# Optimization experiments

Measured on AMD Instinct MI355X. Metric: run time of the kernel, lower is better.

The kernel has to match this reference:

```python
"""Hybrid diffusion / flow-matching backbone over latent tokens with a context prefix.

Inputs:
  x     (BATCH, SEQ, D_MODEL)      noisy latent tokens on a GRID_W-wide grid (row = t // GRID_W, col = t % GRID_W)
  c     (BATCH, D_MODEL)           per-sample conditioning vector (timestep + pooled condition)
  ctx   (BATCH, CTX_LEN, D_MODEL)  context tokens (un-noised prefix, same trunk weights)
  c_ctx (D_MODEL,)                 learned constant conditioning vector for the context tokens
  plus all per-layer parameters (stacked over layers of the same type).
Output:
  (BATCH, SEQ, D_MODEL) latent residual stream after DEPTH layers.

Layer pattern: even layers = [GQA with 2-D axial rotary | bidirectional RG-LRU] as parallel head groups
(one combined input projection, concatenated outputs, one output projection); odd layers = chunked
gMLP spatial gating; every layer is followed by a squared-ReLU MLP. Sandwich RMSNorm + adaLN
shift/scale/gate around every sub-layer.
"""
import jax, jax.numpy as jnp
from jax import lax


D_MODEL = 2048
BATCH = 4
SEQ = 4096
DEPTH = 2

GRID_W = 64
CTX_LEN = 256
N_HEADS = 8
N_KV_HEADS = 2
HEAD_DIM = 128
ATTN_W = N_HEADS * HEAD_DIM
KV_W = N_KV_HEADS * HEAD_DIM
Q_BLOCK = 128
ROPE_THETA = 10000.0
ROPE_PAIRS = HEAD_DIM // 4
D_RNN = 1024
RNN_BLOCKS = 8
RNN_BLOCK_W = D_RNN // RNN_BLOCKS
CONV_W = 4
RG_C = 8.0
AR_IN = ATTN_W + 2 * KV_W + 2 * D_RNN
AR_OUT = ATTN_W + D_RNN
D_GM = 2048
GM_GROUPS = 16
GM_GROUP_W = D_GM // GM_GROUPS
CHUNK = 128
D_FF = 4 * D_MODEL
EPS = 1e-6
N_EVEN = (DEPTH + 1) // 2
N_ODD = DEPTH // 2


def rms_norm(x, g):
    xf = x.astype(jnp.float32)
    y = xf * lax.rsqrt(jnp.mean(xf * xf, axis=-1, keepdims=True) + EPS)
    return (y * g.astype(jnp.float32)).astype(x.dtype)


def layer_norm(x, g, b):
    xf = x.astype(jnp.float32)
    mu = jnp.mean(xf, axis=-1, keepdims=True)
    xc = xf - mu
    y = xc * lax.rsqrt(jnp.mean(xc * xc, axis=-1, keepdims=True) + EPS)
    return (y * g.astype(jnp.float32) + b.astype(jnp.float32)).astype(x.dtype)


def modulate(h, shift, scale):
    return h * (1 + scale) + shift


def axial_angles(n):
    rows = n // GRID_W
    r_idx, c_idx = jnp.meshgrid(jnp.arange(rows), jnp.arange(GRID_W), indexing='ij')
    r_idx = r_idx.reshape(-1).astype(jnp.float32)
    c_idx = c_idx.reshape(-1).astype(jnp.float32)
    freqs = ROPE_THETA ** (-jnp.arange(ROPE_PAIRS, dtype=jnp.float32) / ROPE_PAIRS)
    return r_idx[:, None] * freqs, c_idx[:, None] * freqs


def rope_1d(x, ang):
    x1, x2 = jnp.split(x.astype(jnp.float32), 2, axis=-1)
    cos = jnp.cos(ang)[None, :, None, :]
    sin = jnp.sin(ang)[None, :, None, :]
    return jnp.concatenate([x1 * cos - x2 * sin, x2 * cos + x1 * sin], axis=-1)


def rope_2d(x, ang_row, ang_col):
    half = HEAD_DIM // 2
    out = jnp.concatenate([rope_1d(x[..., :half], ang_row), rope_1d(x[..., half:], ang_col)], axis=-1)
    return out.astype(x.dtype)


def gqa_attend(q, k, v):
    bsz, n = q.shape[0], q.shape[1]
    nb = n // Q_BLOCK
    groups = N_HEADS // N_KV_HEADS
    scale = HEAD_DIM ** -0.5
    qb = q.reshape(bsz, nb, Q_BLOCK, N_KV_HEADS, groups, HEAD_DIM).transpose(1, 0, 2, 3, 4, 5)

    def one_block(qi):
        s = jnp.einsum('bqkgd,btkd->bkgqt', qi, k).astype(jnp.float32) * scale
        p = jax.nn.softmax(s, axis=-1).astype(v.dtype)
        return jnp.einsum('bkgqt,btkd->bqkgd', p, v)

    o = lax.map(one_block, qb)
    return o.transpose(1, 0, 2, 3, 4, 5).reshape(bsz, n, N_HEADS * HEAD_DIM)


def centred_dwconv(x, w, b):
    n = x.shape[1]
    left = CONV_W // 2
    xp = jnp.pad(x, ((0, 0), (left, CONV_W - 1 - left), (0, 0)))
    y = b
    for j in range(CONV_W):
        y = y + xp[:, j:j + n] * w[j]
    return y


def block_diag(x, w, b):
    xb = x.reshape(x.shape[0], x.shape[1], RNN_BLOCKS, RNN_BLOCK_W)
    return jnp.einsum('bsnc,ncd->bsnd', xb, w).reshape(x.shape) + b


def rglru_direction(x, wa, ba, wx, bx, lam, h0, reverse):
    r = jax.nn.sigmoid(block_diag(x, wa, ba).astype(jnp.float32))
    i = jax.nn.sigmoid(block_diag(x, wx, bx).astype(jnp.float32))
    log_a = -RG_C * r * jax.nn.softplus(-lam.astype(jnp.float32))
    a = jnp.exp(log_a)
    b = jnp.sqrt(-jnp.expm1(2.0 * log_a)) * (i * x.astype(jnp.float32))

    def combine(lhs, rhs):
        return (lhs[0] * rhs[0], rhs[0] * lhs[1] + rhs[1])

    a_cum, h = lax.associative_scan(combine, (a, b), reverse=reverse, axis=1)
    h = h + a_cum * h0[:, None, :]
    final = h[:, 0] if reverse else h[:, -1]
    return h, final


def mix_attn_rglru(hl, hc, w_in, q_g, k_g, conv_w, conv_b, wa, ba, wx, bx, lam, w_out, need_ctx):
    s1 = ATTN_W
    s2 = s1 + KV_W
    s3 = s2 + KV_W
    s4 = s3 + D_RNN

    def project(h):
        bsz, n = h.shape[0], h.shape[1]
        q, k, v, xr, gr = jnp.split(h @ w_in, [s1, s2, s3, s4], axis=-1)
        q = rms_norm(q.reshape(bsz, n, N_HEADS, HEAD_DIM), q_g)
        k = rms_norm(k.reshape(bsz, n, N_KV_HEADS, HEAD_DIM), k_g)
        v = v.reshape(bsz, n, N_KV_HEADS, HEAD_DIM)
        xr = centred_dwconv(xr, conv_w, conv_b)
        return q, k, v, xr, gr

    ql, kl, vl, xl, gl = project(hl)
    qc, kc, vc, xc, gc = project(hc)

    ang_r, ang_c = axial_angles(hl.shape[1])
    ql = rope_2d(ql, ang_r, ang_c)
    kl = rope_2d(kl, ang_r, ang_c)
    k_all = jnp.concatenate([kc, kl], axis=1)
    v_all = jnp.concatenate([vc, vl], axis=1)
    attn_l = gqa_attend(ql, k_all, v_all)

    zeros = jnp.zeros((hc.shape[0], D_RNN), jnp.float32)
    hcf, fin_f = rglru_direction(xc, wa[0], ba[0], wx[0], bx[0], lam[0], zeros, False)
    hcb, fin_b = rglru_direction(xc, wa[1], ba[1], wx[1], bx[1], lam[1], zeros, True)
    hlf, _ = rglru_direction(xl, wa[0], ba[0], wx[0], bx[0], lam[0], fin_f, False)
    hlb, _ = rglru_direction(xl, wa[1], ba[1], wx[1], bx[1], lam[1], fin_b, True)
    rnn_l = ((hlf + hlb) * jax.nn.gelu(gl.astype(jnp.float32))).astype(hl.dtype)
    out_l = jnp.concatenate([attn_l, rnn_l], axis=-1) @ w_out

    out_c = None
    if need_ctx:
        attn_c = gqa_attend(qc, kc, vc)
        rnn_c = ((hcf + hcb) * jax.nn.gelu(gc.astype(jnp.float32))).astype(hc.dtype)
        out_c = jnp.concatenate([attn_c, rnn_c], axis=-1) @ w_out
    return out_l, out_c


def chunk_gmlp(h, w_in, b_in, v_g, v_b, w_sp, b_sp, w_out):
    bsz, n = h.shape[0], h.shape[1]
    z = jax.nn.gelu(h @ w_in + b_in)
    u, v = jnp.split(z, 2, axis=-1)
    v = layer_norm(v, v_g, v_b)
    v = v.reshape(bsz, n // CHUNK, CHUNK, GM_GROUPS, GM_GROUP_W)
    sv = jnp.einsum('gpq,bcqgd->bcpgd', w_sp, v) + b_sp.T[None, None, :, :, None]
    return (u * sv.reshape(bsz, n, D_GM)) @ w_out


def sq_relu_mlp(h, w1, w2):
    return jnp.square(jax.nn.relu(h @ w1)) @ w2


def setup_inputs(seed: int = 0) -> dict:
    key = jax.random.key(seed)
    ks = jax.random.split(key, 32)
    f32 = jnp.float32
    D = D_MODEL

    def nrm(k, shape, scale):
        return jax.random.normal(k, shape, f32) * scale

    lam_u = jax.random.uniform(ks[20], (N_EVEN, 2, D_RNN), f32, 0.9, 0.999)
    a0 = lam_u ** (1.0 / RG_C)
    return {
        'x': nrm(ks[0], (BATCH, SEQ, D), 1.0),
        'c': nrm(ks[1], (BATCH, D), 1.0),
        'ctx': nrm(ks[2], (BATCH, CTX_LEN, D), 1.0),
        'c_ctx': nrm(ks[3], (D,), 1.0),
        'w_mod': nrm(ks[4], (DEPTH, D, 6 * D), 0.5 * D ** -0.5),
        'b_mod': nrm(ks[5], (DEPTH, 6 * D), 0.02),
        'norm_g': 1.0 + nrm(ks[6], (DEPTH, 4, D), 0.02),
        'w_ff_in': nrm(ks[7], (DEPTH, D, D_FF), D ** -0.5),
        'w_ff_out': nrm(ks[8], (DEPTH, D_FF, D), D_FF ** -0.5),
        'ar_w_in': nrm(ks[9], (N_EVEN, D, AR_IN), D ** -0.5),
        'ar_q_g': 1.0 + nrm(ks[10], (N_EVEN, HEAD_DIM), 0.02),
        'ar_k_g': 1.0 + nrm(ks[11], (N_EVEN, HEAD_DIM), 0.02),
        'ar_conv_w': nrm(ks[12], (N_EVEN, CONV_W, D_RNN), CONV_W ** -0.5),
        'ar_conv_b': nrm(ks[13], (N_EVEN, D_RNN), 0.02),
        'ar_wa': nrm(ks[14], (N_EVEN, 2, RNN_BLOCKS, RNN_BLOCK_W, RNN_BLOCK_W), RNN_BLOCK_W ** -0.5),
        'ar_ba': nrm(ks[15], (N_EVEN, 2, D_RNN), 0.02),
        'ar_wx': nrm(ks[16], (N_EVEN, 2, RNN_BLOCKS, RNN_BLOCK_W, RNN_BLOCK_W), RNN_BLOCK_W ** -0.5),
        'ar_bx': nrm(ks[17], (N_EVEN, 2, D_RNN), 0.02),
        'ar_lambda': jnp.log(a0) - jnp.log1p(-a0),
        'ar_w_out': nrm(ks[18], (N_EVEN, AR_OUT, D), AR_OUT ** -0.5),
        'gm_w_in': nrm(ks[19], (N_ODD, D, 2 * D_GM), D ** -0.5),
        'gm_b_in': nrm(ks[21], (N_ODD, 2 * D_GM), 0.02),
        'gm_v_g': 1.0 + nrm(ks[22], (N_ODD, D_GM), 0.02),
        'gm_v_b': nrm(ks[23], (N_ODD, D_GM), 0.02),
        'gm_w_sp': nrm(ks[24], (N_ODD, GM_GROUPS, CHUNK, CHUNK), CHUNK ** -0.5),
        'gm_b_sp': 1.0 + nrm(ks[25], (N_ODD, GM_GROUPS, CHUNK), 0.02),
        'gm_w_out': nrm(ks[26], (N_ODD, D_GM, D), D_GM ** -0.5),
    }


def reference(x, c, ctx, c_ctx, w_mod, b_mod, norm_g, w_ff_in, w_ff_out, ar_w_in, ar_q_g, ar_k_g, ar_conv_w, ar_conv_b, ar_wa, ar_ba, ar_wx, ar_bx, ar_lambda, ar_w_out, gm_w_in, gm_b_in, gm_v_g, gm_v_b, gm_w_sp, gm_b_sp, gm_w_out):
    xl, xc = x, ctx
    s_c = jax.nn.silu(c)
    s_ctx = jax.nn.silu(c_ctx)
    for i in range(DEPTH):
        j = i // 2
        need_ctx = any(l % 2 == 0 for l in range(i + 1, DEPTH))
        g = norm_g[i]
        ml = jnp.split((s_c @ w_mod[i] + b_mod[i])[:, None, :], 6, axis=-1)
        mc = jnp.split((s_ctx @ w_mod[i] + b_mod[i])[None, None, :], 6, axis=-1)
        hl = modulate(rms_norm(xl, g[0]), ml[0], ml[1])
        oc = None
        if i % 2 == 0:
            hc = modulate(rms_norm(xc, g[0]), mc[0], mc[1])
            ol, oc = mix_attn_rglru(hl, hc, ar_w_in[j], ar_q_g[j], ar_k_g[j], ar_conv_w[j], ar_conv_b[j],
                                    ar_wa[j], ar_ba[j], ar_wx[j], ar_bx[j], ar_lambda[j], ar_w_out[j], need_ctx)
        else:
            ol = chunk_gmlp(hl, gm_w_in[j], gm_b_in[j], gm_v_g[j], gm_v_b[j], gm_w_sp[j], gm_b_sp[j], gm_w_out[j])
            if need_ctx:
                hc = modulate(rms_norm(xc, g[0]), mc[0], mc[1])
                oc = chunk_gmlp(hc, gm_w_in[j], gm_b_in[j], gm_v_g[j], gm_v_b[j], gm_w_sp[j], gm_b_sp[j], gm_w_out[j])
        xl = xl + ml[2] * rms_norm(ol, g[1])
        hl = modulate(rms_norm(xl, g[2]), ml[3], ml[4])
        xl = xl + ml[5] * rms_norm(sq_relu_mlp(hl, w_ff_in[i], w_ff_out[i]), g[3])
        if need_ctx:
            xc = xc + mc[2] * rms_norm(oc, g[1])
            hc = modulate(rms_norm(xc, g[2]), mc[3], mc[4])
            xc = xc + mc[5] * rms_norm(sq_relu_mlp(hc, w_ff_in[i], w_ff_out[i]), g[3])
    return xl
```

## Files before the change

### kernel.hip

```cpp
#include <hip/hip_runtime.h>
#include <hip/hip_cooperative_groups.h>
#include <hip/hip_bf16.h>
#include <cstdio>
#include <cstdint>
namespace pg8 {
#define PG8_LAS __attribute__((address_space(3)))
typedef unsigned short bf16_t;
typedef short bf16x8 __attribute__((ext_vector_type(8)));
typedef float f32x4 __attribute__((ext_vector_type(4)));
typedef unsigned u32x4 __attribute__((ext_vector_type(4)));
constexpr int BM = 256, BK = 64, HALF = 128, HTB = HALF * BK * 2  , STAGE_BYTES = 8 * HTB, NXCD = 8, WGM = 8;

__host__ __device__ __forceinline__ int lds_byte(int r, int c) { const int st = (r >> 4) * 2 + (c >> 5), rr = r & 15, cc = c & 31, ob = rr * 64 + cc * 2; return st * 1024 + (ob ^ (((ob >> 9) & 1) << 5)); }
__host__ __device__ __forceinline__ void stage_rc(int b, int& R, int& C) { const int st = b / 1024, sb = b % 1024, swz = sb ^ (((sb >> 9) & 1) << 5); R = (st >> 1) * 16 + swz / 64; C = (st & 1) * 32 + (swz % 64) / 2; }
__host__ __device__ __forceinline__ int perm32(int rho) { const int n = rho >> 4, i = rho & 15; return 8 * (i >> 2) + 4 * n + (i & 3); }

struct Unit { int pm, pn; };
struct Gemm { const bf16_t* A; const bf16_t* Bt; int M, N, K; };

struct StaticOrder {
    int nM, nN, nwg, G, c;
    __host__ __device__ void init(int M, int N, int G_, int c_) { nM = M / BM; nN = N / BM; nwg = nM * nN; G = G_; c = c_; }
    __host__ __device__ bool next(int i, Unit& u) const {
        const long L = (long)i * G + c; if (L >= nwg) return false;
// ... 459 lines not shown
    if (o) {
        float ov[32]; float ss = 0.f;
#pragma unroll
        for (int j = 0; j < 4; ++j) { const u32x4 w = *(const u32x4*)(o + j * 512 + lane * 8);
#pragma unroll
            for (int e = 0; e < 4; ++e) { ov[j * 8 + 2 * e] = __uint_as_float(w[e] << 16); ov[j * 8 + 2 * e + 1] = __uint_as_float(w[e] & 0xffff0000u); } }
#pragma unroll
        for (int i = 0; i < 32; ++i) ss += ov[i] * ov[i];
        const float rstd = rsqrtf(wave_sum(ss) * (1.0f / DM) + EPS);
#pragma unroll
        for (int j = 0; j < 4; ++j) { const int e0 = j * 512 + lane * 8;
            const f32x4 ga = *(const f32x4*)(g_o + e0), gb = *(const f32x4*)(g_o + e0 + 4), ta = *(const f32x4*)(gate + e0), tb = *(const f32x4*)(gate + e0 + 4);
#pragma unroll
            for (int e = 0; e < 4; ++e) { x[j * 8 + e] += ta[e] * (ov[j * 8 + e] * rstd * ga[e]); x[j * 8 + 4 + e] += tb[e] * (ov[j * 8 + 4 + e] * rstd * gb[e]); } }
    }
    if (xl_out_) {
        if (OUT16) { bf16_t* xl_out = (bf16_t*)xl_out_;
#pragma unroll
            for (int j = 0; j < 4; ++j) { u32x4 w; w.x = pk2(x[j * 8 + 0], x[j * 8 + 1]); w.y = pk2(x[j * 8 + 2], x[j * 8 + 3]); w.z = pk2(x[j * 8 + 4], x[j * 8 + 5]); w.w = pk2(x[j * 8 + 6], x[j * 8 + 7]);
                *(u32x4*)(xl_out + j * 512 + lane * 8) = w;
#pragma unroll
                for (int e = 0; e < 4; ++e) { x[j * 8 + 2 * e] = __uint_as_float(w[e] << 16); x[j * 8 + 2 * e + 1] = __uint_as_float(w[e] & 0xffff0000u); } }
        } else { float* xl_out = (float*)xl_out_;
#pragma unroll
        for (int j = 0; j < 4; ++j) { float* wp = xl_out + j * 512 + lane * 8;
            *(f32x4*)wp = (f32x4){x[j * 8 + 0], x[j * 8 + 1], x[j * 8 + 2], x[j * 8 + 3]}; *(f32x4*)(wp + 4) = (f32x4){x[j * 8 + 4], x[j * 8 + 5], x[j * 8 + 6], x[j * 8 + 7]}; }
        }
    }
    if (h) {
        float ss = 0.f;
#pragma unroll
        for (int i = 0; i < 32; ++i) ss += x[i] * x[i];
        const float rstd = rsqrtf(wave_sum(ss) * (1.0f / DM) + EPS);
#pragma unroll
        for (int j = 0; j < 4; ++j) { const int e0 = j * 512 + lane * 8; float hv[8];
            const f32x4 ga = *(const f32x4*)(g_n + e0), gb = *(const f32x4*)(g_n + e0 + 4), sa = *(const f32x4*)(scale + e0), sb = *(const f32x4*)(scale + e0 + 4),
                        ha = *(const f32x4*)(shift + e0), hb = *(const f32x4*)(shift + e0 + 4);
#pragma unroll
            for (int e = 0; e < 4; ++e) { hv[e] = x[j * 8 + e] * rstd * ga[e] * (1.0f + sa[e]) + ha[e]; hv[4 + e] = x[j * 8 + 4 + e] * rstd * gb[e] * (1.0f + sb[e]) + hb[e]; }
            u32x4 w; w.x = pk2(hv[0], hv[1]); w.y = pk2(hv[2], hv[3]); w.z = pk2(hv[4], hv[5]); w.w = pk2(hv[6], hv[7]);
            *(u32x4*)(h + e0) = w; }
    }
}

struct PanelOrder {
    int c, G;
    __device__ __forceinline__ bool next(int i, pg8::Unit& u) const { if (i >= 2 || G != 256) return false; const int xcd = c & 7, slot = c >> 3; u.pm = i * 32 + xcd * 4 + (slot >> 3); u.pn = slot & 7; return true; }
    __device__ __forceinline__ void a_ready(const pg8::Unit&) const {}
    __device__ __forceinline__ void done(const pg8::Unit&) const {}
};
template <bool RES16, bool OUT16> struct EpiPanel {
    static constexpr bool PERM = true, AFTER_DRAIN = false;
    bf16_t* O; unsigned* cnt;
    const void* res; const float* g_o; const float* gate; void* xl_out; const float* g_n; const float* shift; const float* scale; bf16_t* H;
    __device__ __forceinline__ void operator()(const pg8::f32x4 (&acc)[2][2][4][2], const pg8::Unit& u, int wr, int wc, int fr, int fq) const {
        const int row0 = u.pm * 256 + wr * 64 + fr, col0 = u.pn * 256 + wc * 32 + 8 * fq;
#pragma unroll
        for (int ai = 0; ai < 2; ++ai)
#pragma unroll
            for (int m = 0; m < 4; ++m) { bf16_t* rowp = O + (size_t)(row0 + ai * 128 + m * 16) * DM + col0;
#pragma unroll
                for (int bj = 0; bj < 2; ++bj) { const pg8::f32x4 v0 = acc[ai][bj][m][0], v1 = acc[ai][bj][m][1];
                    u32x4 w; w.x = pk2(v0[0], v0[1]); w.y = pk2(v0[2], v0[3]); w.z = pk2(v1[0], v1[1]); w.w = pk2(v1[2], v1[3]);
                    asm volatile("global_store_dwordx4 %0, %1, off sc1\n\ts_nop 2" :: "v"(rowp + bj * 128), "v"(w) : "memory"); } }
        asm volatile("s_waitcnt vmcnt(0)" ::: "memory");
        __builtin_amdgcn_s_barrier();
        if (threadIdx.x == 0) {
            unsigned* cw = cnt + 64 * u.pm;
            __hip_atomic_fetch_add(cw, 1u, __ATOMIC_RELAXED, __HIP_MEMORY_SCOPE_AGENT);
            unsigned spins = 0;
            while (__hip_atomic_load(cw, __ATOMIC_RELAXED, __HIP_MEMORY_SCOPE_AGENT) < 8u) { __builtin_amdgcn_s_sleep(2); if (++spins > (1u << 18)) break; }
            __builtin_amdgcn_fence(__ATOMIC_ACQUIRE, "agent");
            asm volatile("s_waitcnt vmcnt(0)" ::: "memory");
        }
        __builtin_amdgcn_s_barrier();
        asm volatile("" ::: "memory");
        const int wave = __builtin_amdgcn_readfirstlane(threadIdx.x >> 6), lane = threadIdx.x & 63;
#pragma unroll 1
        for (int k = 0; k < 4; ++k) { const int row = u.pm * 256 + u.pn * 32 + wave * 4 + k, b = row / SEQ;
            row_op<RES16, OUT16>((const char*)res + (size_t)row * DM * (RES16 ? 2 : 4), O + (size_t)row * DM, g_o, gate + (size_t)b * NMOD, (char*)xl_out + (size_t)row * DM * (OUT16 ? 2 : 4), g_n, shift + (size_t)b * NMOD, scale + (size_t)b * NMOD, H ? H + (size_t)row * DM : nullptr, lane); }
    }
};

__device__ __forceinline__ void k_post(bf16_t* PROJ, const float* kg, int gw, int NGW, int lane) {
    const int half = lane >> 5, l = lane & 31, head = l >> 4, c = l & 15;
    const int dm = c * 8, dother = dm ^ 32;
    float gown[8], goth[8];
#pragma unroll
    for (int i = 0; i < 8; ++i) { gown[i] = kg[dm + i]; goth[i] = kg[dother + i]; }
    const float sgn = (c & 4) ? 1.f : -1.f;
    for (int rp = gw; rp < MT / 2; rp += NGW) {
        const int row = rp * 2 + half, pos = row % TKV; const bool latent = pos >= CTX; const int t = pos - CTX;
        bf16_t* kp = PROJ + (size_t)row * AR_IN + 1024 + head * 128 + dm;
        const u32x4 raw = *(const u32x4*)kp;
        u32x4 oth;
#pragma unroll
        for (int e = 0; e < 4; ++e) oth[e] = (unsigned)__shfl_xor((int)raw[e], 4);
        float v[8], w[8]; float ss = 0.f;
#pragma unroll
        for (int e = 0; e < 4; ++e) { v[2 * e] = __uint_as_float(raw[e] << 16); v[2 * e + 1] = __uint_as_float(raw[e] & 0xffff0000u); w[2 * e] = __uint_as_float(oth[e] << 16); w[2 * e + 1] = __uint_as_float(oth[e] & 0xffff0000u); }
#pragma unroll
        for (int i = 0; i < 8; ++i) ss += v[i] * v[i];
        ss += __shfl_xor(ss, 1); ss += __shfl_xor(ss, 2); ss += __shfl_xor(ss, 4); ss += __shfl_xor(ss, 8);
        const float rstd = rsqrtf(ss * (1.0f / 128.0f) + EPS);
        const float apos = (float)((c < 8) ? (t >> 6) : (t & 63));
        float o[8];
#pragma unroll
        for (int i = 0; i < 8; ++i) { float cs = 1.f, sn = 0.f;
            if (latent) { const float freq = exp2f(-(float)(8 * (c & 3) + i) * (13.287712379549449f / 32.0f)); float ar = apos * freq * 0.15915494309189535f; ar -= floorf(ar);
                sn = __builtin_amdgcn_sinf(ar); cs = __builtin_amdgcn_cosf(ar); }
            o[i] = (v[i] * rstd * gown[i]) * cs + sgn * (w[i] * rstd * goth[i]) * sn; }
        u32x4 ov; ov.x = pk2(o[0], o[1]); ov.y = pk2(o[2], o[3]); ov.z = pk2(o[4], o[5]); ov.w = pk2(o[6], o[7]);
        *(u32x4*)kp = ov;
    }
}

constexpr int NCH = 34;
__device__ __forceinline__ float sigm_fast(float x) { return __builtin_amdgcn_rcpf(1.0f + __builtin_amdgcn_exp2f(-1.4426950408889634f * x)); }
template <int PASS>
__device__ __forceinline__ void rglru_pass(const float* const* in, unsigned char* ws, LAS unsigned char* lds, int bid, int G, int tid) {
    asm volatile("" : "+v"(tid));
    const bf16_t* PROJ = (const bf16_t*)(ws + WS_BIG);
    float* SUMA = (float*)(ws + WS_SUMA); float* SUMH = (float*)(ws + WS_SUMH); const float* CARRY = (const float*)(ws + WS_CARRY);
    const bf16_t* WA = (const bf16_t*)(ws + WS_WA); const bf16_t* WX = (const bf16_t*)(ws + WS_WX);
    bf16_t* A2 = (bf16_t*)(ws + WS_A2);
    u32x4* AB0 = (u32x4*)(ws + WS_H); u32x4* AB1 = (u32x4*)(ws + WS_OL);
    const float* conv_w = in[12]; const float* conv_b = in[13]; const float* ba = in[15]; const float* bx = in[17]; const float* lam = in[18];
    LAS bf16_t* XA = (LAS bf16_t*)lds;
    LAS bf16_t* GL = (LAS bf16_t*)(lds + 34816);
    const int lane = tid & 63, wave = __builtin_amdgcn_readfirstlane(tid >> 6), quad = lane >> 4, l15 = lane & 15, ch = 16 * wave + l15;
    LAS float* HF = (LAS float*)(lds + 69632) + wave * 2048 + lane;
    constexpr int NT = (PASS == 1 ? 136 : 128) * 8;
    int cur_nb = -1;
    bf16x8 wfa[2][4], wfx[2][4]; float bav[2], bxv[2], spv[2];
    const int cs8 = (tid & 15) * 8, g4 = tid >> 4;
    u32x4 xr[7], glr[4];
#define RG_DECODE(tt_, nb_, b_, j_, sb_, len_, gc_) do { nb_ = (tt_) & 7; int rest_ = (tt_) >> 3; \
        if (PASS == 1 && rest_ < 8) { b_ = rest_ >> 1; j_ = rest_ & 1; sb_ = b_ * TKV; len_ = CTX; gc_ = j_; } \
        else { if (PASS == 1) rest_ -= 8; b_ = rest_ >> 5; j_ = rest_ & 31; sb_ = b_ * TKV + CTX; len_ = SEQ; gc_ = 2 + j_; } } while (0)
#define RG_LOAD(tt_) do { int nb_, b_, j_, sb_, len_, gc_; RG_DECODE(tt_, nb_, b_, j_, sb_, len_, gc_); (void)gc_; const int cg_ = nb_ * 128 + cs8; \
        _Pragma("unroll") for (int r = 0; r < 7; ++r) { const int tq_ = j_ * 128 + 4 * g4 + r - 2; \
            xr[r] = (tq_ >= 0 && tq_ < len_) ? *(const u32x4*)(PROJ + (size_t)(sb_ + tq_) * AR_IN + 1536 + cg_) : (u32x4){0u, 0u, 0u, 0u}; } \
        } while (0)
    if (bid < NT) RG_LOAD(bid);
    for (int t = bid; t < NT; t += G) {
        int nb, b, j, seqbase, len, gc; RG_DECODE(t, nb, b, j, seqbase, len, gc); (void)len;
        const int t0 = j * 128, chg = nb * 128 + ch;
        if (nb != cur_nb) {
            cur_nb = nb;
#pragma unroll
            for (int d = 0; d < 2; ++d) {
                const bf16_t* wa = WA + ((size_t)(d * 8 + nb) * 128 + ch) * 128 + quad * 8; const bf16_t* wx = WX + ((size_t)(d * 8 + nb) * 128 + ch) * 128 + quad * 8;
#pragma unroll
                for (int ks = 0; ks < 4; ++ks) { wfa[d][ks] = *(const bf16x8*)(wa + 32 * ks); wfx[d][ks] = *(const bf16x8*)(wx + 32 * ks); }
                bav[d] = ba[d * 1024 + chg]; bxv[d] = bx[d * 1024 + chg]; spv[d] = 11.541560327111707f * log1pf(__expf(-lam[d * 1024 + chg]));
            }
        }
        if (PASS == 2) {
#pragma unroll
            for (int tk = 0; tk < 4; ++tk) glr[tk] = *(const u32x4*)(PROJ + (size_t)(seqbase + t0 + 4 * g4 + tk) * AR_IN + 2560 + nb * 128 + cs8);
        }
        float cf = 0.f, cb = 0.f;
        if (PASS == 2) { cf = CARRY[((size_t)(0 * NB + b) * 32 + j) * 1024 + chg]; cb = CARRY[((size_t)(1 * NB + b) * 32 + j) * 1024 + chg]; }
        __syncthreads();
        {
            const int cg = nb * 128 + cs8;
// ... 274 lines not shown
    }
#undef GM_LOAD
#undef GM_ROT
}

#define XB_TMO      128
#define XB_XCNT(j)  (256  + 64 * (j))
#define XB_XSUB(j)  (1280 + 64 * (j))
#define XB_XGEN(j)  (2304 + 64 * (j))
#define XB_TOP      3328
#define XB_TOPGEN   3392
#define XCD_BAR_WORDS 3456
#define XB_SPIN_CAP (1u << 18)

__device__ __forceinline__ unsigned xb_ld(unsigned* p)              { return __hip_atomic_load(p, __ATOMIC_RELAXED, __HIP_MEMORY_SCOPE_AGENT); }
__device__ __forceinline__ unsigned xb_add(unsigned* p, unsigned v) { return __hip_atomic_fetch_add(p, v, __ATOMIC_RELAXED, __HIP_MEMORY_SCOPE_AGENT); }
__device__ __forceinline__ unsigned xb_xcc_id() { return (unsigned)__builtin_amdgcn_s_getreg((3 << 11) | 20) & 0xFu; }
#define XB_SPIN(cond, bar) do { unsigned _sp = 0; while (cond) { __builtin_amdgcn_s_sleep(1); \
    if ((++_sp & 255u) == 0u) { if (xb_ld(&(bar)[XB_TMO])) break; if (_sp > XB_SPIN_CAP) { atomicAdd(&(bar)[XB_TMO], 1u); break; } } } } while (0)

struct XcdBarrier {
    unsigned* bar; unsigned x;
    volatile LAS unsigned* st;
};

__device__ __forceinline__ XcdBarrier xcd_barrier_post(unsigned* bar, volatile LAS unsigned* st) {
    XcdBarrier b; b.bar = bar; b.x = xb_xcc_id(); b.st = st;
    if (threadIdx.x == 0) (void)xb_add(&bar[XB_XCNT(b.x)], 1u);
    return b;
}
__device__ __forceinline__ void xcd_barrier_complete(unsigned* bar, unsigned x, unsigned& nloc, unsigned& nx) {
    const unsigned G = gridDim.x * gridDim.y * gridDim.z;
    unsigned sum, cnt, mine, sp = 0u;
    for (;;) {
        sum = 0u; cnt = 0u; mine = 0u;
#pragma unroll
        for (unsigned j = 0; j < 16; ++j) { const unsigned c = xb_ld(&bar[XB_XCNT(j)]); sum += c; cnt += (c > 0u) ? 1u : 0u; mine = (j == x) ? c : mine; }
        if (sum == G) break;
        __builtin_amdgcn_s_sleep(1);
        if ((++sp & 255u) == 0u) { if (xb_ld(&bar[XB_TMO])) break; if (sp > XB_SPIN_CAP) { atomicAdd(&bar[XB_TMO], 1u); break; } }
    }
    nloc = mine > 0u ? mine : 1u; nx = cnt > 0u ? cnt : 1u;
}

__device__ __forceinline__ void xcd_barrier(const XcdBarrier& b) {
    asm volatile("s_waitcnt vmcnt(0)" ::: "memory");
    __syncthreads();
    if (threadIdx.x == 0) {
        unsigned* bar = b.bar;
        __builtin_amdgcn_s_waitcnt(0);
        unsigned nloc = b.st[0], nx = b.st[1];
        if (nloc == 0u) { xcd_barrier_complete(bar, b.x, nloc, nx); b.st[0] = nloc; b.st[1] = nx; }
        const unsigned old = xb_add(&bar[XB_XSUB(b.x)], 1u);
        const unsigned gen = old / nloc;
        if (old + 1u == (gen + 1u) * nloc) {
            __builtin_amdgcn_fence(__ATOMIC_RELEASE, "agent");
            asm volatile("s_waitcnt vmcnt(0)" ::: "memory");
            const unsigned og = xb_add(&bar[XB_TOP], 1u);
            const unsigned tg = og / nx;
            if (og + 1u == (tg + 1u) * nx) xb_add(&bar[XB_TOPGEN], 1u);
            else XB_SPIN(xb_ld(&bar[XB_TOPGEN]) == tg, bar);
            __builtin_amdgcn_fence(__ATOMIC_ACQUIRE, "agent");
            xb_add(&bar[XB_XGEN(b.x)], 1u);
            asm volatile("s_waitcnt vmcnt(0)" ::: "memory");
        } else {
            XB_SPIN(xb_ld(&bar[XB_XGEN(b.x)]) == gen, bar);
            __builtin_amdgcn_fence(__ATOMIC_ACQUIRE, "agent");
            asm volatile("s_waitcnt vmcnt(0)" ::: "memory");
        }
    }
    __syncthreads();
}

__global__ void __launch_bounds__(NTHREADS) mega(Params P) {
    extern __shared__ __attribute__((aligned(16))) unsigned char lds_raw[];
    cg::grid_group grid = cg::this_grid();
    LAS unsigned char* lds = (LAS unsigned char*)lds_raw;
    const int tid = threadIdx.x, lane = tid & 63, wave = __builtin_amdgcn_readfirstlane(tid >> 6), bid = blockIdx.x, G = gridDim.x;
    const int gw = bid * 8 + wave, NGW = G * 8;
    unsigned char* ws = P.ws;
    volatile LAS unsigned* MISC = (volatile LAS unsigned*)(lds + LDS_BYTES - 16);
    if (tid < 4) MISC[tid] = 0u;
    __syncthreads();
    unsigned* BAR = (unsigned*)(ws + WS_CNT + 65536);
    const int lo = P.ph_lo, hi = P.ph_hi;
    const float* x = P.in[0]; const float* ctx = P.in[2]; const float* normg = P.in[6];
    float* MOD = (float*)(ws + WS_MOD);
    bf16_t* XL = (bf16_t*)(ws + WS_XL);
    unsigned* CNT = (unsigned*)(ws + WS_CNT);
    bf16_t* H = (bf16_t*)(ws + WS_H); bf16_t* BIG = (bf16_t*)(ws + WS_BIG); bf16_t* A2 = (bf16_t*)(ws + WS_A2); bf16_t* OL = (bf16_t*)(ws + WS_OL);
#ifndef REPMASK
#define REPMASK 0
#endif
#define IN(k) (lo <= (k) && (k) < hi)
#define REP(k) _Pragma("unroll") for (int rep_ = 0; rep_ <= ((REPMASK >> (k)) & 1); ++rep_)
#define SEAM(k) do { if (IN(k)) xcd_barrier(xbar); } while (0)
#define MODP(layer, r, slot) (MOD + (size_t)((layer) * 5 + (r)) * NMOD + (slot) * DM)
#define NG(layer, k) (normg + ((layer) * 4 + (k)) * DM)

    if (IN(0)) REP(0) {
        for (int i = bid * NTHREADS + tid; i < 4 * 4096; i += G * NTHREADS) CNT[i] = 0u;
        if (bid == 0) for (int i = tid; i < XCD_BAR_WORDS; i += NTHREADS) BAR[i] = 0u;
        p0_mod(P.in[1], P.in[3], P.in[4], P.in[5], MOD, lds, bid, G, tid);
        __syncthreads();
        p0_weights(P.in, ws, lds, bid, G, tid);
        __syncthreads();
    }
    grid.sync();
    const XcdBarrier xbar = xcd_barrier_post(BAR, MISC);
    if (IN(1)) REP(1) {
        f32x4 xn[8];
#define P1_SRC(row_) (((row_) % TKV) >= CTX ? x + (size_t)(((row_) / TKV) * SEQ + ((row_) % TKV) - CTX) * DM : ctx + (size_t)(((row_) / TKV) * CTX + ((row_) % TKV)) * DM)
#define P1_LOAD(row_) do { const float* s_ = P1_SRC(row_); _Pragma("unroll") for (int j = 0; j < 4; ++j) { xn[2 * j] = *(const f32x4*)(s_ + j * 512 + lane * 8); xn[2 * j + 1] = *(const f32x4*)(s_ + j * 512 + lane * 8 + 4); } } while (0)
        if (gw < MT) P1_LOAD(gw);
        for (int row = gw; row < MT; row += NGW) {
            const int b_ = row / TKV, pos = row % TKV; const int r = pos >= CTX ? b_ : 4;
            f32x4 xv[8]; float ss = 0.f;
#pragma unroll
            for (int i = 0; i < 8; ++i) { xv[i] = xn[i]; ss += (xv[i][0] * xv[i][0] + xv[i][1] * xv[i][1]) + (xv[i][2] * xv[i][2] + xv[i][3] * xv[i][3]); }
            if (row + NGW < MT) P1_LOAD(row + NGW);
            const float rstd = rsqrtf(wave_sum(ss) * (1.0f / DM) + EPS);
            const float* g_n = NG(0, 0); const float* shift = MODP(0, r, 0); const float* scale = MODP(0, r, 1); bf16_t* h = H + (size_t)row * DM;
#pragma unroll
            for (int j = 0; j < 4; ++j) { const int e0 = j * 512 + lane * 8; float hv[8];
                const f32x4 ga = *(const f32x4*)(g_n + e0), gb = *(const f32x4*)(g_n + e0 + 4), sa = *(const f32x4*)(scale + e0), sb = *(const f32x4*)(scale + e0 + 4),
                            ha = *(const f32x4*)(shift + e0), hb = *(const f32x4*)(shift + e0 + 4);
#pragma unroll
                for (int e = 0; e < 4; ++e) { hv[e] = xv[2 * j][e] * rstd * ga[e] * (1.0f + sa[e]) + ha[e]; hv[4 + e] = xv[2 * j + 1][e] * rstd * gb[e] * (1.0f + sb[e]) + hb[e]; }
                u32x4 w; w.x = pk2(hv[0], hv[1]); w.y = pk2(hv[2], hv[3]); w.z = pk2(hv[4], hv[5]); w.w = pk2(hv[6], hv[7]);
                *(u32x4*)(h + e0) = w; }
        }
#undef P1_LOAD
#undef P1_SRC
    }
    SEAM(1);
    if (IN(2)) REP(2) {
        pg8::Gemm g{H, (const bf16_t*)(ws + WS_WIN), MT, AR_IN, DM}; pg8::StaticOrder S; S.init(MT, AR_IN, G, bid);
        pg8::EpiAct<0> E{BIG, AR_IN, nullptr};
        pg8::gemm_phase<pg8::EpiAct<0>, pg8::StaticOrder, true, true>(lds, g, S, E);
    }
    SEAM(2);
    if (IN(3)) REP(3) {
        if (rep_ == 0) { if (G == 256) { if (bid >= 64) k_post(BIG, P.in[11], (bid - 64) * 8 + wave, 192 * 8, lane); } else k_post(BIG, P.in[11], gw, NGW, lane); }
        __syncthreads();
        rglru_pass<1>(P.in, ws, lds, bid, G, tid);
    }
    SEAM(3);
    if (IN(4)) {
        rglru_carry(ws, bid * NTHREADS + tid);
        xcd_barrier(xbar);
        for (int u = bid; u < 512; u += G) {
            const int bv = u & 255, jj = u >> 8, combo = bv & 7, local = bv >> 3, b = combo >> 1, kvh = combo & 1, idx = local * 2 + jj, hig = idx >> 4, qb = idx & 15, h = kvh * 4 + hig;
            att::q_prep<att::bf16>((att::bf16*)BIG + (size_t)(b * TKV + CTX + qb * 256) * AR_IN + h * 128, P.in[10], qb * 256);
        }
        for (int u0 = bid; u0 < 512 * (((REPMASK >> 4) & 1) + 1); u0 += G) { const int u = u0 & 511;
            const int bv = u & 255, jj = u >> 8, combo = bv & 7, local = bv >> 3, b = combo >> 1, kvh = combo & 1, idx = local * 2 + jj, hig = idx >> 4, qb = idx & 15, h = kvh * 4 + hig;
            const att::bf16* Qb = (const att::bf16*)BIG + (size_t)(b * TKV + CTX + qb * 256) * AR_IN + h * 128;
            const att::bf16* Kh = (const att::bf16*)BIG + (size_t)b * TKV * AR_IN + 1024 + kvh * 128; const att::bf16* Vh = (const att::bf16*)BIG + (size_t)b * TKV * AR_IN + 1280 + kvh * 128;
            att::bf16* Ob = (att::bf16*)A2 + (size_t)(b * SEQ + qb * 256) * DM + h * 128;
            att::attn_dense_body<att::bf16>(Qb, Kh, Vh, Ob, TKV, (char*)lds_raw, P.in[10], qb * 256);
            __syncthreads();
        }
        _Pragma("unroll") for (int r2_ = 0; r2_ <= ((REPMASK >> 18) & 1); ++r2_) rglru_pass2(ws, lds, bid, G, tid);
    }
    SEAM(4);
    if (IN(5)) {
        pg8::Gemm g{A2, (const bf16_t*)(ws + WS_WOUT), ML, DM, DM}; PanelOrder S{bid, G};
        EpiPanel<false, true> E{OL, CNT + 0 * 4096, x, NG(0, 1), MODP(0, 0, 2), XL, NG(0, 2), MODP(0, 0, 3), MODP(0, 0, 4), H};
        pg8::gemm_phase<EpiPanel<false, true>, PanelOrder, true, true>(lds, g, S, E);
    }
    SEAM(5);
    if (IN(7)) REP(7) {
        pg8::Gemm g{H, (const bf16_t*)(ws + WS_WFF1), ML, DFF, DM}; pg8::StaticOrder S; S.init(ML, DFF, G, bid);
        pg8::EpiAct<2> E{BIG, DFF, nullptr};
        pg8::gemm_phase<pg8::EpiAct<2>, pg8::StaticOrder, true, true>(lds, g, S, E);
    }
    SEAM(7);
    if (IN(8)) {
        pg8::Gemm g{BIG, (const bf16_t*)(ws + WS_WFF2), ML, DM, DFF}; PanelOrder S{bid, G};
        EpiPanel<true, true> E{OL, CNT + 1 * 4096, XL, NG(0, 3), MODP(0, 0, 5), XL, NG(1, 0), MODP(1, 0, 0), MODP(1, 0, 1), H};
        pg8::gemm_phase<EpiPanel<true, true>, PanelOrder, true, true>(lds, g, S, E);
    }
    SEAM(8);
    if (IN(10)) REP(10) {
        pg8::Gemm g{H, (const bf16_t*)(ws + WS_WGIN), ML, 4096, DM}; pg8::StaticOrder S; S.init(ML, 4096, G, bid);
        pg8::EpiAct<3> E{BIG, 4096, P.in[21], (float*)(ws + WS_PART)};
        pg8::gemm_phase<pg8::EpiAct<3>, pg8::StaticOrder, true, true>(lds, g, S, E);
    }
    SEAM(10);
    if (IN(12)) REP(12) { gm_spatial_pass(P.in, ws, lds, bid, G, tid); }
    SEAM(12);
    if (IN(13)) {
        pg8::Gemm g{A2, (const bf16_t*)(ws + WS_WGOUT), ML, DM, DM}; PanelOrder S{bid, G};
        EpiPanel<true, true> E{OL, CNT + 2 * 4096, XL, NG(1, 1), MODP(1, 0, 2), XL, NG(1, 2), MODP(1, 0, 3), MODP(1, 0, 4), H};
        pg8::gemm_phase<EpiPanel<true, true>, PanelOrder, true, true>(lds, g, S, E);
    }
    SEAM(13);
    if (IN(15)) REP(15) {
        pg8::Gemm g{H, (const bf16_t*)(ws + WS_WFF1) + (size_t)DM * DFF, ML, DFF, DM}; pg8::StaticOrder S; S.init(ML, DFF, G, bid);
        pg8::EpiAct<2> E{BIG, DFF, nullptr};
        pg8::gemm_phase<pg8::EpiAct<2>, pg8::StaticOrder, true, true>(lds, g, S, E);
    }
    SEAM(15);
    if (IN(16)) {
        pg8::Gemm g{BIG, (const bf16_t*)(ws + WS_WFF2) + (size_t)DM * DFF, ML, DM, DFF}; PanelOrder S{bid, G};
        EpiPanel<true, false> E{OL, CNT + 3 * 4096, XL, NG(1, 3), MODP(1, 0, 5), P.out, nullptr, nullptr, nullptr, nullptr};
        pg8::gemm_phase<EpiPanel<true, false>, PanelOrder, true, true>(lds, g, S, E);
    }
}

constexpr int NPHASE = 18;
#ifndef MK_PER_PHASE
#define MK_PER_PHASE 0
#endif
extern "C" void kernel_launch(void* const* d_in, const int* in_sizes, int n_in, void* d_out, int out_size, void* d_ws, size_t ws_size, hipStream_t stream) {
    static int grid = 0;
    if (grid == 0) {
        if (n_in != 27 || in_sizes[0] != ML * DM || out_size != ML * DM || ws_size < WS_END) { fprintf(stderr, "kernel_launch: unexpected shapes / workspace (n_in %d, ws %zu < %zu)\n", n_in, ws_size, (size_t)WS_END); grid = -1; return; }
        int dev = 0, cus = 0, per_cu = 0;
        if (hipGetDevice(&dev) != hipSuccess || hipDeviceGetAttribute(&cus, hipDeviceAttributeMultiprocessorCount, dev) != hipSuccess) { grid = -1; return; }
        if (hipFuncSetAttribute((const void*)mega, hipFuncAttributeMaxDynamicSharedMemorySize, LDS_BYTES) != hipSuccess) { fprintf(stderr, "kernel_launch: hipFuncSetAttribute failed\n"); grid = -1; return; }
        if (hipOccupancyMaxActiveBlocksPerMultiprocessor(&per_cu, (const void*)mega, NTHREADS, LDS_BYTES) != hipSuccess || per_cu < 1) { fprintf(stderr, "kernel_launch: occupancy query says %d\n", per_cu); per_cu = 1; }
        (void)hipGetLastError();
        grid = cus * 1;
    }
    if (grid < 0) return;
    Params p{};
    for (int i = 0; i < 27; ++i) p.in[i] = (const float*)d_in[i];
    p.out = (float*)d_out; p.ws = (unsigned char*)d_ws;
#if MK_PER_PHASE
    for (int ph = 0; ph < NPHASE; ++ph) { p.ph_lo = ph; p.ph_hi = ph + 1; hipLaunchKernelGGL(mega, dim3(grid), dim3(NTHREADS), LDS_BYTES, stream, p); }
#else
    p.ph_lo = 0; p.ph_hi = NPHASE;
    void* args[] = {&p};
    hipError_t e = hipLaunchCooperativeKernel((const void*)mega, dim3(grid), dim3(NTHREADS), args, LDS_BYTES, stream);
    if (e != hipSuccess) fprintf(stderr, "kernel_launch: cooperative launch failed: %s (grid %d)\n", hipGetErrorString(e), grid);
#endif
}
```

Baseline: 3.361 ms.

## Fuse panel GEMM epilogues in registers with cross-block row sum-of-squares exchange

The old panel epilogue stored GEMM output to an OL buffer and then reread it for the row-wise RMSNorm, residual add, adaLN modulation and next-layer prenorm. The new epilogue keeps accumulators in registers. It computes partial per-row sums of squares and publishes them to a global stats buffer. It then spins on a per-row-panel counter until all 64 tiles have contributed before applying the norms, and does this twice when the next H is needed. This removes the OL write and reread at the cost of extra global atomics and spin-waits, which can serialize tiles in a row panel if they are not co-resident. Phase 1 is also switched to the shared row_op helper, dropping its manual prefetch.

```diff
diff --git a/kernel.hip b/kernel.hip
--- a/kernel.hip
+++ b/kernel.hip
@@ -565,6 +565,91 @@
     }
 };
 
+struct RowSS {
+    float* xb; unsigned* cnt;
+    __device__ __forceinline__ void run(const pg8::f32x4 (&v)[2][2][4][2], const pg8::Unit& u, int wr, int wc, int fr, int fq, LAS unsigned char* xl, int wid, int lane) const {
+        LAS float* Pp = (LAS float*)xl;
+        LAS float* S = (LAS float*)(xl + 4096);
+#pragma unroll
+        for (int ai = 0; ai < 2; ++ai)
+#pragma unroll
+            for (int mm = 0; mm < 4; ++mm) { float s = 0.f;
+#pragma unroll
+                for (int bj = 0; bj < 2; ++bj)
+#pragma unroll
+                    for (int n = 0; n < 2; ++n) { const pg8::f32x4 t = v[ai][bj][mm][n]; s += (t[0] * t[0] + t[1] * t[1]) + (t[2] * t[2] + t[3] * t[3]); }
+                s += __shfl_xor(s, 16); s += __shfl_xor(s, 32);
+                if (fq == 0) Pp[(ai * 128 + wr * 64 + mm * 16 + fr) * 4 + wc] = s; }
+        asm volatile("s_waitcnt lgkmcnt(0)" ::: "memory"); __builtin_amdgcn_s_barrier(); asm volatile("" ::: "memory");
+        const int row = wid * 32 + (lane & 31);
+        if (lane < 32) { const f32x4 p4 = *(const LAS f32x4*)&Pp[row * 4];
+            __hip_atomic_store(xb + ((size_t)u.pm * 256 + row) * 8 + u.pn, (p4[0] + p4[1]) + (p4[2] + p4[3]), __ATOMIC_RELAXED, __HIP_MEMORY_SCOPE_AGENT); }
+        asm volatile("s_waitcnt vmcnt(0)" ::: "memory");
+        if (lane == 0) __hip_atomic_fetch_add(cnt + 64 * u.pm, 1u, __ATOMIC_RELAXED, __HIP_MEMORY_SCOPE_AGENT);
+        if (wid == 0) { unsigned spins = 0;
+            while ((unsigned)__builtin_amdgcn_readfirstlane(__hip_atomic_load(cnt + 64 * u.pm, __ATOMIC_RELAXED, __HIP_MEMORY_SCOPE_AGENT)) < 64u) { __builtin_amdgcn_s_sleep(1); if (++spins > (1u << 18)) break; }
+            __builtin_amdgcn_fence(__ATOMIC_ACQUIRE, "agent"); }
+        asm volatile("s_waitcnt vmcnt(0) lgkmcnt(0)" ::: "memory"); __builtin_amdgcn_s_barrier(); asm volatile("" ::: "memory");
+        if (lane < 32) { const float* sl = xb + ((size_t)u.pm * 256 + row) * 8; const f32x4 a = *(const f32x4*)sl, b = *(const f32x4*)(sl + 4);
+            S[row] = rsqrtf(((a[0] + a[1]) + (a[2] + a[3]) + (b[0] + b[1]) + (b[2] + b[3])) * (1.0f / DM) + EPS); }
+        asm volatile("s_waitcnt lgkmcnt(0)" ::: "memory"); __builtin_amdgcn_s_barrier(); asm volatile("" ::: "memory");
+    }
+};
+template <bool RES16, bool OUT16> struct EpiPanelReg {
+    static constexpr bool PERM = true, AFTER_DRAIN = false;
+    RowSS e1, e2; LAS unsigned char* xl;
+    const void* res; const float* g_o; const float* gate; void* xl_out; const float* g_n; const float* shift; const float* scale; bf16_t* H;
+    __device__ __forceinline__ void operator()(pg8::f32x4 (&acc)[2][2][4][2], const pg8::Unit& u, int wr, int wc, int fr, int fq) const {
+        asm volatile("" : "+v"(fr), "+v"(fq));
+        const int wid = __builtin_amdgcn_readfirstlane(threadIdx.x >> 6), lane = threadIdx.x & 63;
+        const LAS float* S = (const LAS float*)(xl + 4096);
+        const int bb = (u.pm * 256) / SEQ, colb = u.pn * 256 + wc * 32 + 8 * fq;
+        e1.run(acc, u, wr, wc, fr, fq, xl, wid, lane);
+        {
+            f32x4 c1[2][2];
+#pragma unroll
+            for (int bj = 0; bj < 2; ++bj)
+#pragma unroll
+                for (int n = 0; n < 2; ++n) { const int c = colb + bj * 128 + 4 * n; c1[bj][n] = *(const f32x4*)(gate + (size_t)bb * NMOD + c) * *(const f32x4*)(g_o + c); }
+#pragma unroll
+            for (int ai = 0; ai < 2; ++ai)
+#pragma unroll
+                for (int mm = 0; mm < 4; ++mm) { const int r = ai * 128 + wr * 64 + mm * 16 + fr; const float rs = S[r]; const size_t ro = (size_t)(u.pm * 256 + r) * DM + colb;
+#pragma unroll
+                    for (int bj = 0; bj < 2; ++bj) { f32x4 x0, x1;
+                        if (RES16) { const u32x4 w = *(const u32x4*)((const bf16_t*)res + ro + bj * 128);
+                            x0 = (f32x4){__uint_as_float(w.x << 16), __uint_as_float(w.x & 0xffff0000u), __uint_as_float(w.y << 16), __uint_as_float(w.y & 0xffff0000u)};
+                            x1 = (f32x4){__uint_as_float(w.z << 16), __uint_as_float(w.z & 0xffff0000u), __uint_as_float(w.w << 16), __uint_as_float(w.w & 0xffff0000u)}; }
+                        else { x0 = *(const f32x4*)((const float*)res + ro + bj * 128); x1 = *(const f32x4*)((const float*)res + ro + bj * 128 + 4); }
+                        x0 += c1[bj][0] * (acc[ai][bj][mm][0] * rs); x1 += c1[bj][1] * (acc[ai][bj][mm][1] * rs);
+                        if (OUT16) { u32x4 w; w.x = pk2(x0[0], x0[1]); w.y = pk2(x0[2], x0[3]); w.z = pk2(x1[0], x1[1]); w.w = pk2(x1[2], x1[3]);
+                            *(u32x4*)((bf16_t*)xl_out + ro + bj * 128) = w;
+                            x0 = (f32x4){__uint_as_float(w.x << 16), __uint_as_float(w.x & 0xffff0000u), __uint_as_float(w.y << 16), __uint_as_float(w.y & 0xffff0000u)};
+                            x1 = (f32x4){__uint_as_float(w.z << 16), __uint_as_float(w.z & 0xffff0000u), __uint_as_float(w.w << 16), __uint_as_float(w.w & 0xffff0000u)}; }
+                        else { *(f32x4*)((float*)xl_out + ro + bj * 128) = x0; *(f32x4*)((float*)xl_out + ro + bj * 128 + 4) = x1; }
+                        acc[ai][bj][mm][0] = x0; acc[ai][bj][mm][1] = x1; }
+                    asm volatile("" ::: "memory"); }
+        }
+        if (H) {
+            e2.run(acc, u, wr, wc, fr, fq, xl, wid, lane);
+            f32x4 c2[2][2], c3[2][2];
+#pragma unroll
+            for (int bj = 0; bj < 2; ++bj)
+#pragma unroll
+                for (int n = 0; n < 2; ++n) { const int c = colb + bj * 128 + 4 * n; c2[bj][n] = *(const f32x4*)(g_n + c) * (*(const f32x4*)(scale + (size_t)bb * NMOD + c) + 1.0f); c3[bj][n] = *(const f32x4*)(shift + (size_t)bb * NMOD + c); }
+#pragma unroll
+            for (int ai = 0; ai < 2; ++ai)
+#pragma unroll
+                for (int mm = 0; mm < 4; ++mm) { const int r = ai * 128 + wr * 64 + mm * 16 + fr; const float rs = S[r]; const size_t ro = (size_t)(u.pm * 256 + r) * DM + colb;
+#pragma unroll
+                    for (int bj = 0; bj < 2; ++bj) { const f32x4 h0 = acc[ai][bj][mm][0] * rs * c2[bj][0] + c3[bj][0], h1 = acc[ai][bj][mm][1] * rs * c2[bj][1] + c3[bj][1];
+                        u32x4 w; w.x = pk2(h0[0], h0[1]); w.y = pk2(h0[2], h0[3]); w.z = pk2(h1[0], h1[1]); w.w = pk2(h1[2], h1[3]);
+                        *(u32x4*)(H + ro + bj * 128) = w; }
+                    asm volatile("" ::: "memory"); }
+        }
+    }
+};
+
 __device__ __forceinline__ void k_post(bf16_t* PROJ, const float* kg, int gw, int NGW, int lane) {
     const int half = lane >> 5, l = lane & 31, head = l >> 4, c = l & 15;
     const int dm = c * 8, dother = dm ^ 32;
@@ -1005,7 +1090,8 @@
     volatile LAS unsigned* MISC = (volatile LAS unsigned*)(lds + LDS_BYTES - 16);
     if (tid < 4) MISC[tid] = 0u;
     __syncthreads();
-    unsigned* BAR = (unsigned*)(ws + WS_CNT + 65536);
+    float* XB = (float*)(ws + WS_STATS);
+    unsigned* BAR = (unsigned*)(ws + WS_CNT + 262144);
     const int lo = P.ph_lo, hi = P.ph_hi;
     const float* x = P.in[0]; const float* ctx = P.in[2]; const float* normg = P.in[6];
     float* MOD = (float*)(ws + WS_MOD);
@@ -1022,7 +1108,7 @@
 #define NG(layer, k) (normg + ((layer) * 4 + (k)) * DM)
 
     if (IN(0)) REP(0) {
-        for (int i = bid * NTHREADS + tid; i < 4 * 4096; i += G * NTHREADS) CNT[i] = 0u;
+        for (int i = bid * NTHREADS + tid; i < 8 * 4096; i += G * NTHREADS) CNT[i] = 0u;
         if (bid == 0) for (int i = tid; i < XCD_BAR_WORDS; i += NTHREADS) BAR[i] = 0u;
         p0_mod(P.in[1], P.in[3], P.in[4], P.in[5], MOD, lds, bid, G, tid);
         __syncthreads();
@@ -1032,29 +1118,11 @@
     grid.sync();
     const XcdBarrier xbar = xcd_barrier_post(BAR, MISC);
     if (IN(1)) REP(1) {
-        f32x4 xn[8];
-#define P1_SRC(row_) (((row_) % TKV) >= CTX ? x + (size_t)(((row_) / TKV) * SEQ + ((row_) % TKV) - CTX) * DM : ctx + (size_t)(((row_) / TKV) * CTX + ((row_) % TKV)) * DM)
-#define P1_LOAD(row_) do { const float* s_ = P1_SRC(row_); _Pragma("unroll") for (int j = 0; j < 4; ++j) { xn[2 * j] = *(const f32x4*)(s_ + j * 512 + lane * 8); xn[2 * j + 1] = *(const f32x4*)(s_ + j * 512 + lane * 8 + 4); } } while (0)
-        if (gw < MT) P1_LOAD(gw);
         for (int row = gw; row < MT; row += NGW) {
-            const int b_ = row / TKV, pos = row % TKV; const int r = pos >= CTX ? b_ : 4;
-            f32x4 xv[8]; float ss = 0.f;
-#pragma unroll
-            for (int i = 0; i < 8; ++i) { xv[i] = xn[i]; ss += (xv[i][0] * xv[i][0] + xv[i][1] * xv[i][1]) + (xv[i][2] * xv[i][2] + xv[i][3] * xv[i][3]); }
-            if (row + NGW < MT) P1_LOAD(row + NGW);
-            const float rstd = rsqrtf(wave_sum(ss) * (1.0f / DM) + EPS);
-            const float* g_n = NG(0, 0); const float* shift = MODP(0, r, 0); const float* scale = MODP(0, r, 1); bf16_t* h = H + (size_t)row * DM;
-#pragma unroll
-            for (int j = 0; j < 4; ++j) { const int e0 = j * 512 + lane * 8; float hv[8];
-                const f32x4 ga = *(const f32x4*)(g_n + e0), gb = *(const f32x4*)(g_n + e0 + 4), sa = *(const f32x4*)(scale + e0), sb = *(const f32x4*)(scale + e0 + 4),
-                            ha = *(const f32x4*)(shift + e0), hb = *(const f32x4*)(shift + e0 + 4);
-#pragma unroll
-                for (int e = 0; e < 4; ++e) { hv[e] = xv[2 * j][e] * rstd * ga[e] * (1.0f + sa[e]) + ha[e]; hv[4 + e] = xv[2 * j + 1][e] * rstd * gb[e] * (1.0f + sb[e]) + hb[e]; }
-                u32x4 w; w.x = pk2(hv[0], hv[1]); w.y = pk2(hv[2], hv[3]); w.z = pk2(hv[4], hv[5]); w.w = pk2(hv[6], hv[7]);
-                *(u32x4*)(h + e0) = w; }
-        }
-#undef P1_LOAD
-#undef P1_SRC
+            const int b_ = row / TKV, pos = row % TKV; const bool latent = pos >= CTX; const int r = latent ? b_ : 4;
+            const float* res = latent ? x + (size_t)(b_ * SEQ + pos - CTX) * DM : ctx + (size_t)(b_ * CTX + pos) * DM;
+            row_op<false, false>(res, nullptr, nullptr, nullptr, nullptr, NG(0, 0), MODP(0, r, 0), MODP(0, r, 1), H + (size_t)row * DM, lane);
+        }
     }
     SEAM(1);
     if (IN(2)) REP(2) {
@@ -1089,8 +1157,8 @@
     SEAM(4);
     if (IN(5)) {
         pg8::Gemm g{A2, (const bf16_t*)(ws + WS_WOUT), ML, DM, DM}; PanelOrder S{bid, G};
-        EpiPanel<false, true> E{OL, CNT + 0 * 4096, x, NG(0, 1), MODP(0, 0, 2), XL, NG(0, 2), MODP(0, 0, 3), MODP(0, 0, 4), H};
-        pg8::gemm_phase<EpiPanel<false, true>, PanelOrder, true, true>(lds, g, S, E);
+        EpiPanelReg<false, true> E{{XB, CNT + 0 * 4096}, {XB + 131072, CNT + 1 * 4096}, lds + 131072, x, NG(0, 1), MODP(0, 0, 2), XL, NG(0, 2), MODP(0, 0, 3), MODP(0, 0, 4), H};
+        pg8::gemm_phase<EpiPanelReg<false, true>, PanelOrder, true, true>(lds, g, S, E);
     }
     SEAM(5);
     if (IN(7)) REP(7) {
@@ -1101,8 +1169,8 @@
     SEAM(7);
     if (IN(8)) {
         pg8::Gemm g{BIG, (const bf16_t*)(ws + WS_WFF2), ML, DM, DFF}; PanelOrder S{bid, G};
-        EpiPanel<true, true> E{OL, CNT + 1 * 4096, XL, NG(0, 3), MODP(0, 0, 5), XL, NG(1, 0), MODP(1, 0, 0), MODP(1, 0, 1), H};
-        pg8::gemm_phase<EpiPanel<true, true>, PanelOrder, true, true>(lds, g, S, E);
+        EpiPanelReg<true, true> E{{XB, CNT + 2 * 4096}, {XB + 131072, CNT + 3 * 4096}, lds + 131072, XL, NG(0, 3), MODP(0, 0, 5), XL, NG(1, 0), MODP(1, 0, 0), MODP(1, 0, 1), H};
+        pg8::gemm_phase<EpiPanelReg<true, true>, PanelOrder, true, true>(lds, g, S, E);
     }
     SEAM(8);
     if (IN(10)) REP(10) {
@@ -1115,8 +1183,8 @@
     SEAM(12);
     if (IN(13)) {
         pg8::Gemm g{A2, (const bf16_t*)(ws + WS_WGOUT), ML, DM, DM}; PanelOrder S{bid, G};
-        EpiPanel<true, true> E{OL, CNT + 2 * 4096, XL, NG(1, 1), MODP(1, 0, 2), XL, NG(1, 2), MODP(1, 0, 3), MODP(1, 0, 4), H};
-        pg8::gemm_phase<EpiPanel<true, true>, PanelOrder, true, true>(lds, g, S, E);
+        EpiPanelReg<true, true> E{{XB, CNT + 4 * 4096}, {XB + 131072, CNT + 5 * 4096}, lds + 131072, XL, NG(1, 1), MODP(1, 0, 2), XL, NG(1, 2), MODP(1, 0, 3), MODP(1, 0, 4), H};
+        pg8::gemm_phase<EpiPanelReg<true, true>, PanelOrder, true, true>(lds, g, S, E);
     }
     SEAM(13);
     if (IN(15)) REP(15) {
@@ -1127,8 +1195,8 @@
     SEAM(15);
     if (IN(16)) {
         pg8::Gemm g{BIG, (const bf16_t*)(ws + WS_WFF2) + (size_t)DM * DFF, ML, DM, DFF}; PanelOrder S{bid, G};
-        EpiPanel<true, false> E{OL, CNT + 3 * 4096, XL, NG(1, 3), MODP(1, 0, 5), P.out, nullptr, nullptr, nullptr, nullptr};
-        pg8::gemm_phase<EpiPanel<true, false>, PanelOrder, true, true>(lds, g, S, E);
+        EpiPanelReg<true, false> E{{XB, CNT + 6 * 4096}, {XB + 131072, CNT + 7 * 4096}, lds + 131072, XL, NG(1, 3), MODP(1, 0, 5), P.out, nullptr, nullptr, nullptr, nullptr};
+        pg8::gemm_phase<EpiPanelReg<true, false>, PanelOrder, true, true>(lds, g, S, E);
     }
 }
 
```

Result: faster. 3.241 ms (-3.6%).
